# Performance work log

Hardware: AMD Instinct MI355X
Metric: run time of the kernel (lower is better)

The kernel has to match this reference:

```python
import math
import jax
import jax.numpy as jnp
from jax import lax
import numpy as np

D_MODEL = 1024
BATCH = 2
SEQ = 16384
DEPTH = 2

GRID_W = 64
CTX_LEN = 256

HY_WIDTH = D_MODEL // 4
NA_HEAD_DIM = 64
NA_WIDTH = D_MODEL // 2
NA_HEADS = NA_WIDTH // NA_HEAD_DIM
LRU_WIDTH = D_MODEL // 4
LRU_BLOCKS = 4
MIX_WIDTH = HY_WIDTH + NA_WIDTH + LRU_WIDTH
IN_WIDTH = 3 * HY_WIDTH + 3 * NA_WIDTH + 2 * LRU_WIDTH

HY_ORDER = 2
HY_SHORT_CONV = 3
HY_BANDS = 16
HY_EMB = 2 * HY_BANDS + 1
HY_FILTER_HIDDEN = 64
HY_FAST_DECAY = 0.3
HY_SLOW_DECAY = 1.5
HY_DECAY_TARGET = 1e-2

NA_WIN_ROWS = 8
NA_WIN_COLS = 16
NA_COL_BLOCK = 16
NA_KEY_COLS = 32

LRU_CONV = 4
LRU_C = 8.0

D_FF = -(-8 * D_MODEL // (3 * 256)) * 256
RMS_EPS = 1e-6
NEG_INF = -1e30


def rmsnorm(x, g):
    xf = x.astype(jnp.float32)
    y = xf * lax.rsqrt(jnp.mean(xf * xf, axis=-1, keepdims=True) + RMS_EPS)
    return (y * g.astype(jnp.float32)).astype(x.dtype)


def modulation(cond, w, b):
    m = jax.nn.silu(cond) @ w + b
    return jnp.split(m, 6, axis=-1)


def conv_centred(x, w, b):
    K = w.shape[0]
    L = x.shape[1]
    pl = K // 2
    pr = K - 1 - pl
    xp = jnp.pad(x, ((0, 0), (pl, pr), (0, 0)))
    y = b
    for k in range(K):
        y = y + w[k] * xp[:, k:k + L]
    return y


def hyena_filters(L, f_w1, f_b1, f_w2, f_b2, f_w3, f_freq):
    t = jnp.arange(L, dtype=jnp.float32) / L
    bands = jnp.arange(1, HY_BANDS + 1, dtype=jnp.float32)
    ang = 2.0 * math.pi * t[:, None] * bands[None, :]
    z = jnp.concatenate([t[:, None], jnp.cos(ang), jnp.sin(ang)], axis=-1)
    h = jnp.sin(f_freq[0] * (z @ f_w1 + f_b1))
    h = jnp.sin(f_freq[1] * (h @ f_w2 + f_b2))
    k = (h @ f_w3).astype(jnp.float32).reshape(L, HY_ORDER, 2, HY_WIDTH)
    deltas = jnp.abs(jnp.linspace(math.log(HY_DECAY_TARGET) / HY_FAST_DECAY,
                                  math.log(HY_DECAY_TARGET) / HY_SLOW_DECAY,
                                  HY_WIDTH, dtype=jnp.float32))
    k = k * jnp.exp(-t[:, None, None, None] * deltas)
    kf = k[:, :, 0]
    kb = k[:, :, 1]
    k_circ = jnp.concatenate([kf, jnp.zeros_like(kf[:1]), kb[:0:-1]], axis=0)
    k_circ = k_circ / jnp.sum(jnp.abs(k_circ), axis=0, keepdims=True)
    return jnp.fft.rfft(k_circ, axis=0)


def fft_conv(u, k_f):
    L = u.shape[1]
    U = jnp.fft.rfft(u, n=2 * L, axis=1)
    return jnp.fft.irfft(U * k_f[None], n=2 * L, axis=1)[:, :L]


def hyena_mixer(p, conv_w, conv_b, filt, hy_bias):
    L = p.shape[1]
    u = conv_centred(p, conv_w, conv_b).astype(jnp.float32)
    v, x1, x2 = jnp.split(u, 3, axis=-1)
    k_f = hyena_filters(L, *filt)
    z = v
    for n, gate in enumerate((x1, x2)):
        z = gate * (fft_conv(z, k_f[:, n]) + hy_bias[n].astype(jnp.float32) * z)
    return z


def na_static(grid_w):
    n_cb = grid_w // NA_COL_BLOCK
    qc = np.arange(grid_w).reshape(n_cb, NA_COL_BLOCK)
    kc0 = np.clip(np.arange(n_cb) * NA_COL_BLOCK - NA_WIN_COLS // 2, 0, grid_w - NA_KEY_COLS)
    kc = kc0[:, None] + np.arange(NA_KEY_COLS)[None, :]
    start = np.clip(qc - NA_WIN_COLS // 2, 0, grid_w - NA_WIN_COLS)
    valid = (kc[:, None, :] >= start[:, :, None]) & (kc[:, None, :] < start[:, :, None] + NA_WIN_COLS)
    dc = np.clip(kc[:, None, :] - qc[:, :, None], -(NA_WIN_COLS - 1), NA_WIN_COLS - 1) + NA_WIN_COLS - 1
    return kc, valid, dc


def na_latent(q, k, v, k_ctx, v_ctx, rpb, rows):
    B, L, H, dh = q.shape
    kr = min(NA_WIN_ROWS, rows)
    kc, valid, dc = na_static(GRID_W)
    n_cb = kc.shape[0]
    n_loc = kr * NA_KEY_COLS
    scale = dh ** -0.5
    valid = jnp.asarray(valid)[:, :, None, :]
    qg = q.reshape(B, rows, n_cb, NA_COL_BLOCK, H, dh).transpose(1, 0, 4, 2, 3, 5)
    kg = k.reshape(B, rows, GRID_W, H, dh).transpose(0, 3, 1, 2, 4)
    vg = v.reshape(B, rows, GRID_W, H, dh).transpose(0, 3, 1, 2, 4)
    kcx = k_ctx.transpose(0, 2, 1, 3)
    vcx = v_ctx.transpose(0, 2, 1, 3)

    def row_step(args):
        q_r, r = args
        rs = jnp.clip(r - kr // 2, 0, rows - kr)
        k_blk = lax.dynamic_slice_in_dim(kg, rs, kr, axis=2)[:, :, :, kc]
        v_blk = lax.dynamic_slice_in_dim(vg, rs, kr, axis=2)[:, :, :, kc]
        s_loc = jnp.einsum('bhnqd,bhrnkd->bhnqrk', q_r, k_blk).astype(jnp.float32) * scale
        dr = rs + jnp.arange(kr) - r + NA_WIN_ROWS - 1
        bias = rpb[:, dr][:, :, dc].transpose(0, 2, 3, 1, 4)
        s_loc = jnp.where(valid, s_loc + bias[None].astype(jnp.float32), NEG_INF)
        s_ctx = jnp.einsum('bhnqd,bhcd->bhnqc', q_r, kcx).astype(jnp.float32) * scale
        s = jnp.concatenate([s_loc.reshape(B, H, n_cb, NA_COL_BLOCK, n_loc), s_ctx], axis=-1)
        p = jax.nn.softmax(s, axis=-1)
        p_loc = p[..., :n_loc].reshape(B, H, n_cb, NA_COL_BLOCK, kr, NA_KEY_COLS).astype(v.dtype)
        p_ctx = p[..., n_loc:].astype(v.dtype)
        return (jnp.einsum('bhnqrk,bhrnkd->bhnqd', p_loc, v_blk)
                + jnp.einsum('bhnqc,bhcd->bhnqd', p_ctx, vcx))

    o = lax.map(row_step, (qg, jnp.arange(rows)))
    return o.transpose(1, 0, 3, 4, 2, 5).reshape(B, L, H * dh)


def attn_ctx(q, k, v):
    B, Lc, H, dh = q.shape
    s = jnp.einsum('bqhd,bkhd->bhqk', q, k).astype(jnp.float32) * (dh ** -0.5)
    p = jax.nn.softmax(s, axis=-1).astype(v.dtype)
    return jnp.einsum('bhqk,bkhd->bqhd', p, v).reshape(B, Lc, H * dh)


def linear_scan(a, b, h0, reverse):
    idx = -1 if reverse else 0
    b = b.at[:, idx].add(a[:, idx] * h0)

    def combine(e1, e2):
        a1, b1 = e1
        a2, b2 = e2
        return a1 * a2, a2 * b1 + b2

    _, h = lax.associative_scan(combine, (a, b), reverse=reverse, axis=1)
    return h


def rglru_coeffs(u, wa, ba, wi, bi, lam):
    B, L, C = u.shape
    ub = u.reshape(B, L, LRU_BLOCKS, C // LRU_BLOCKS)
    r = jax.nn.sigmoid(jnp.einsum('blnc,ncd->blnd', ub, wa.astype(jnp.float32)).reshape(B, L, C) + ba)
    i = jax.nn.sigmoid(jnp.einsum('blnc,ncd->blnd', ub, wi.astype(jnp.float32)).reshape(B, L, C) + bi)
    log_a = -LRU_C * r * jax.nn.softplus(-lam.astype(jnp.float32))
    a = jnp.exp(log_a)
    b = jnp.sqrt(-jnp.expm1(2.0 * log_a)) * (i * u)
    return a, b


def lru_mixer(p, pc, conv_w, conv_b, wa, ba, wi, bi, lam, with_ctx_out):
    xr, xg = jnp.split(p, 2, axis=-1)
    xr_c, xg_c = jnp.split(pc, 2, axis=-1)
    u = conv_centred(xr, conv_w, conv_b).astype(jnp.float32)
    u_c = conv_centred(xr_c, conv_w, conv_b).astype(jnp.float32)
    h_lat = 0.0
    h_ctx = 0.0
    for d, rev in enumerate((False, True)):
        a_c, b_c = rglru_coeffs(u_c, wa[d], ba[d], wi[d], bi[d], lam[d])
        hc = linear_scan(a_c, b_c, jnp.zeros_like(b_c[:, 0]), rev)
        h_end = hc[:, 0] if rev else hc[:, -1]
        a_l, b_l = rglru_coeffs(u, wa[d], ba[d], wi[d], bi[d], lam[d])
        h_lat = h_lat + linear_scan(a_l, b_l, h_end, rev)
        h_ctx = h_ctx + hc
    y = (h_lat * jax.nn.gelu(xg.astype(jnp.float32))).astype(p.dtype)
    if not with_ctx_out:
        return y, None
    yc = (h_ctx * jax.nn.gelu(xg_c.astype(jnp.float32))).astype(p.dtype)
    return y, yc


def mixer(h, hc, rows, with_ctx_out, w_in, w_out, hy_conv_w, hy_conv_b, hy_filt, hy_bias, na_rpb, lru_params):
    B, L, _ = h.shape
    Lc = hc.shape[1]
    s1 = 3 * HY_WIDTH
    s2 = s1 + 3 * NA_WIDTH
    p = h @ w_in
    pc = hc @ w_in
    y_hy = hyena_mixer(p[..., :s1], hy_conv_w, hy_conv_b, hy_filt, hy_bias).astype(h.dtype)
    qkv = p[..., s1:s2].reshape(B, L, 3, NA_HEADS, NA_HEAD_DIM)
    qkv_c = pc[..., s1:s2].reshape(B, Lc, 3, NA_HEADS, NA_HEAD_DIM)
    y_na = na_latent(qkv[:, :, 0], qkv[:, :, 1], qkv[:, :, 2], qkv_c[:, :, 1], qkv_c[:, :, 2], na_rpb, rows)
    y_lru, yc_lru = lru_mixer(p[..., s2:], pc[..., s2:], *lru_params, with_ctx_out)
    y = jnp.concatenate([y_hy, y_na, y_lru], axis=-1) @ w_out
    if not with_ctx_out:
        return y, None
    yc_hy = hyena_mixer(pc[..., :s1], hy_conv_w, hy_conv_b, hy_filt, hy_bias).astype(hc.dtype)
    yc_na = attn_ctx(qkv_c[:, :, 0], qkv_c[:, :, 1], qkv_c[:, :, 2])
    yc = jnp.concatenate([yc_hy, yc_na, yc_lru], axis=-1) @ w_out
    return y, yc


def swiglu(h, w_gu, w_down):
    g, u = jnp.split(h @ w_gu, 2, axis=-1)
    return (jax.nn.silu(g) * u) @ w_down


def setup_inputs(seed: int = 0) -> dict:
    key = jax.random.key(seed)
    ks = jax.random.split(key, 32)
    f32 = jnp.float32
    D = D_MODEL
    blk = LRU_WIDTH // LRU_BLOCKS

    def nrm(i, shape, scale):
        return scale * jax.random.normal(ks[i], shape, f32)

    a8 = jax.random.uniform(ks[28], (DEPTH, 2, LRU_WIDTH), f32, 0.9, 0.999)
    a_base = a8 ** (1.0 / LRU_C)
    lru_lam = jnp.log(a_base) - jnp.log1p(-a_base)
    return {
        'x': nrm(0, (BATCH, SEQ, D), 1.0),
        'c': nrm(1, (BATCH, D), 1.0),
        'ctx': nrm(2, (BATCH, CTX_LEN, D), 1.0),
        'c_ctx': nrm(3, (D,), 1.0),
        'ada_w': nrm(4, (DEPTH, D, 6 * D), D ** -0.5),
        'ada_b': nrm(5, (DEPTH, 6 * D), 0.02),
        'g_mix_pre': 1.0 + nrm(6, (DEPTH, D), 0.02),
        'g_mix_post': 1.0 + nrm(7, (DEPTH, D), 0.02),
        'g_ffn_pre': 1.0 + nrm(8, (DEPTH, D), 0.02),
        'g_ffn_post': 1.0 + nrm(9, (DEPTH, D), 0.02),
        'w_in': nrm(10, (DEPTH, D, IN_WIDTH), D ** -0.5),
# ... rest of the reference not shown
```

## Files before the change

### kernel.hip

```cpp
#include <hip/hip_runtime.h>
#include <cstdio>
#include <cstdint>
#include <cmath>

#define LAS __attribute__((address_space(3)))
typedef unsigned short bf16_t;
typedef short bf16x8 __attribute__((ext_vector_type(8)));
typedef float f32x4 __attribute__((ext_vector_type(4)));
typedef float f32x2 __attribute__((ext_vector_type(2)));
typedef unsigned u32x4 __attribute__((ext_vector_type(4)));
typedef unsigned u32x2 __attribute__((ext_vector_type(2)));

constexpr int D = 1024, NB = 2, SEQ = 16384, DEPTH = 2, GRIDW = 64, GROWS = 256, CTXL = 256;
constexpr int NLAT = NB * SEQ, NCTX = NB * CTXL, MT = NLAT + NCTX;
constexpr int HYW = 256, NAW = 512, NHEAD = 8, DH = 64, LRW = 256, INW = 2816, DFF = 2816;
constexpr int NPTV = 1280;
constexpr int NQKL = 1536;
constexpr int FPOS = SEQ + CTXL;

constexpr size_t MiB = 1u << 20;
constexpr size_t WS_CTL = 0;
constexpr size_t WS_WIN = 1 * MiB, WS_WOUT = 12 * MiB, WS_WGU = 16 * MiB, WS_WDN = 38 * MiB;
constexpr size_t WS_MOD = 49 * MiB;
constexpr size_t WS_XC = 50 * MiB;
constexpr size_t WS_H2 = 52 * MiB;
constexpr size_t WS_KN = 61 * MiB;
constexpr size_t WS_H = 64 * MiB;
constexpr size_t WS_Y = 129 * MiB;
constexpr size_t WS_PTV = 194 * MiB;
constexpr size_t WS_QKL = WS_PTV + (size_t)NPTV * MT * 2;
constexpr size_t WS_ACT = WS_PTV;
constexpr size_t WS_YMIX = 373 * MiB;
constexpr size_t WS_KF = 438 * MiB;
constexpr size_t WS_KFC = 502 * MiB;
constexpr size_t WS_AGG = 504 * MiB;
constexpr size_t WS_LW = 62 * MiB;
constexpr size_t WS_END = 508 * MiB;
constexpr size_t WS_HF = WS_H, WS_HR = WS_H + (size_t)MT * LRW * 4;
constexpr size_t WS_Z1 = WS_Y;
static_assert(WS_QKL + (size_t)MT * NQKL * 2 <= WS_YMIX && WS_ACT + (size_t)MT * DFF * 2 <= WS_YMIX, "ws map");
static_assert(WS_HR + (size_t)MT * LRW * 4 <= WS_Y && WS_Z1 + (size_t)256 * 2 * SEQ * 4 <= WS_PTV, "ws map");

__device__ __forceinline__ int opaque_i(int v) { asm volatile("" : "+v"(v)); return v; }
__device__ __forceinline__ unsigned f2bf(float f) { unsigned u = __float_as_uint(f); return (u + 0x7fffu + ((u >> 16) & 1u)) >> 16; }
__device__ __forceinline__ unsigned pk2(float lo, float hi) { return f2bf(lo) | (f2bf(hi) << 16); }
__device__ __forceinline__ float bf2f(unsigned h) { return __uint_as_float(h << 16); }
__device__ __forceinline__ float wave_sum(float v) {
#pragma unroll
    for (int o = 1; o < 64; o <<= 1) v += __shfl_xor(v, o);
    return v;
}
__device__ __forceinline__ float wave_max(float v) {
#pragma unroll
    for (int o = 1; o < 64; o <<= 1) v = fmaxf(v, __shfl_xor(v, o));
    return v;
}
__device__ __forceinline__ float silu_f(float g) { return g * __builtin_amdgcn_rcpf(1.0f + __builtin_amdgcn_exp2f(-1.44269504089f * g)); }
__device__ __forceinline__ float sigmoid_f(float g) { return 1.0f / (1.0f + expf(-g)); }
__device__ __forceinline__ float gelu_tanh(float x) { const float u = 0.7978845608028654f * (x + 0.044715f * x * x * x); return 0.5f * x * (1.0f + tanhf(u)); }

namespace pg8 {
constexpr int BM = 256, BK = 64, HALF = 128, HTB = HALF * BK * 2, STAGE_BYTES = 8 * HTB;
#ifndef MK_WGM
#define MK_WGM 8
#endif
constexpr int WGM = MK_WGM;
__host__ __device__ __forceinline__ int lds_byte(int r, int c) { const int st = (r >> 4) * 2 + (c >> 5), rr = r & 15, cc = c & 31, ob = rr * 64 + cc * 2; return st * 1024 + (ob ^ (((ob >> 9) & 1) << 5)); }
__host__ __device__ __forceinline__ void stage_rc(int b, int& R, int& C) { const int st = b / 1024, sb = b % 1024, swz = sb ^ (((sb >> 9) & 1) << 5); R = (st >> 1) * 16 + swz / 64; C = (st & 1) * 32 + (swz % 64) / 2; }
__host__ __device__ __forceinline__ int perm32(int rho) { const int n = rho >> 4, i = rho & 15; return 8 * (i >> 2) + 4 * n + (i & 3); }

struct GSeg { const bf16_t* A; const bf16_t* B; bf16_t* C; int nM, nN, ldc, epi; };
struct GPhase { GSeg s0, s1; int n0, total, K, pad; };
struct Unit { const char* a; const char* b; bf16_t* C; int ldc, epi, pm, pn; };

struct Sched {
    GPhase ph; int G, c;
    __device__ __forceinline__ bool next(int i, Unit& u) const {
        const long L = (long)i * G + c; if (L >= ph.total) return false;
        int wgid = (int)L; { const int nwg = ph.total, q = nwg / 8, r = nwg % 8, xcd = wgid % 8, off = wgid / 8; wgid = (xcd < r ? xcd * (q + 1) : r * (q + 1) + (xcd - r) * q) + off; }
        const bool first = wgid < ph.n0; if (!first) wgid -= ph.n0;
        const bf16_t* A = first ? ph.s0.A : ph.s1.A; const bf16_t* B = first ? ph.s0.B : ph.s1.B; bf16_t* C = first ? ph.s0.C : ph.s1.C;
        const int nM = first ? ph.s0.nM : ph.s1.nM, nN = first ? ph.s0.nN : ph.s1.nN;
        u.ldc = first ? ph.s0.ldc : ph.s1.ldc; u.epi = first ? ph.s0.epi : ph.s1.epi; u.C = C;
        const int nig = WGM * nN, gid = wgid / nig, fm = gid * WGM, gsz = (nM - fm) < WGM ? (nM - fm) : WGM;
        u.pm = fm + ((wgid % nig) % gsz); u.pn = (wgid % nig) / gsz;
        u.a = (const char*)A + (size_t)u.pm * BM * ph.K * 2; u.b = (const char*)B + (size_t)u.pn * BM * ph.K * 2;
        return true;
    }
};
// ... 318 lines not shown
#pragma unroll
          for (int q = q0; q < q0 + 8; ++q) a[q] = conv3_lds((const LAS bf16_t*)lds, t0 + 512 * q, w0, w1, w2, wb);
          asm volatile("" ::: "memory"); }
      bar(); }
#pragma unroll 1
    for (int order = 0; order < 2; ++order) {
        const spec_t* Ke = KFc + (size_t)order * ostride; const spec_t* Ko = Ke + L;
        { const int t1 = opaque(tid);
#pragma unroll
          for (int q = 0; q < 32; ++q) { const unsigned zp = pg8::cvt_pk_bf16(a[q].x, a[q].y); Zs[t1 + 512 * q] = zp; X[p0 + 560 * q] = (f32x2){bf2f(zp & 0xffffu), bf2f(zp >> 16)}; } }
        bar();
#ifdef MK_HY_PM
        if (!(pm & 2))
#endif
        { fwd12(X, tid); pass3<1>(X, tid, const_cast<spec_t*>(Ke), 1.f); inv21(X, tid, a); }
        { const int t2 = opaque(tid);
#pragma unroll
          for (int q = 0; q < 32; ++q) Rs[t2 + 512 * q] = pg8::cvt_pk_bf16(a[q].x, a[q].y); }
        asm volatile("" ::: "memory");
        const int t3 = opaque(tid); const f32x2 base1 = expi(-(float)t3 * (1.0f / 16384.0f));
#pragma unroll
        for (int q = 0; q < 32; ++q) { const unsigned zp = Zs[t3 + 512 * q]; a[q] = (f32x2){bf2f(zp & 0xffffu), bf2f(zp >> 16)}; }
#pragma unroll
        for (int q = 0; q < 32; ++q) X[p0 + 560 * q] = cmul(a[q], wN(base1, q));
        bar();
#ifdef MK_HY_PM
        if (!(pm & 2))
#endif
        { fwd12(X, tid); pass3<1>(X, tid, const_cast<spec_t*>(Ko), 1.f); inv21(X, tid, a); }
        const int grow = (order == 0 ? 256 : 512) + c;
        const float g0 = cw[grow], g1 = cw[768 + grow], g2 = cw[1536 + grow], gb = cb[grow], hb = hbias[order * 256 + c];
        { const int t4 = opaque(tid); const f32x2 base2 = expi(-(float)t4 * (1.0f / 16384.0f));
#pragma unroll
          for (int q0 = 0; q0 < 32; q0 += 16) { unsigned r1p[16];
#pragma unroll
              for (int q = 0; q < 16; ++q) r1p[q] = Rs[t4 + 512 * (q0 + q)];
#pragma unroll
              for (int q = 0; q < 16; ++q) a[q0 + q] = (f32x2){bf2f(r1p[q] & 0xffffu), bf2f(r1p[q] >> 16)} + cmulc(a[q0 + q], wN(base2, q0 + q));
              asm volatile("" ::: "memory"); } }
        bar();
        stage_row(lds, PTV + (size_t)grow * MT, tid);
        bar();
        { const int t5 = opaque(tid);
#pragma unroll
          for (int q0 = 0; q0 < 32; q0 += 16) { unsigned zqp[16];
#pragma unroll
              for (int q = 0; q < 16; ++q) zqp[q] = Zs[t5 + 512 * (q0 + q)];
#pragma unroll
              for (int q = 0; q < 16; ++q) { const f32x2 gt = conv3_lds((const LAS bf16_t*)lds, t5 + 512 * (q0 + q), g0, g1, g2, gb);
                  a[q0 + q] = (f32x2){gt.x * (a[q0 + q].x * (1.0f / (float)N2) + hb * bf2f(zqp[q] & 0xffffu)), gt.y * (a[q0 + q].y * (1.0f / (float)N2) + hb * bf2f(zqp[q] >> 16))}; }
              asm volatile("" ::: "memory"); } }
        bar();
    }
#ifdef MK_HY_PM
    if (!(pm & 1))
#endif
    { bf16_t* yp = YMIX + (size_t)tid * D + c;
#pragma unroll
      for (int q = 0; q < 32; ++q) { { const unsigned pw_ = pg8::cvt_pk_bf16(a[q].x, a[q].y); yp[0] = (bf16_t)(pw_ & 0xffffu); yp[(size_t)SEQ * D] = (bf16_t)(pw_ >> 16); } yp += (size_t)512 * D; asm volatile("" : "+v"(yp)); } }
}
}

constexpr int MK_LDS_BYTES = 147456;
static_assert(fft::LDS_RED + 64 <= MK_LDS_BYTES, "LDS map");
namespace lru {
constexpr int TC = 64, NCH = 260, NSU = 130;
constexpr int RS = 264, RSB = RS * 2;
constexpr int XR_OFF = 0, XR_BYTES = (TC + 3) * RSB;
constexpr int XG_OFF = XR_OFF + XR_BYTES;
constexpr int HY_OFF = XG_OFF + TC * RSB;
constexpr int CW_OFF = HY_OFF + TC * RSB;
constexpr int CAR_OFF = CW_OFF + 5 * 1024;
constexpr int U_OFF = CAR_OFF + 4 * 1024;
constexpr int LDS_END = U_OFF + TC * RSB;
static_assert(LDS_END <= 147456 - 64 && (U_OFF % 16) == 0 && (XG_OFF % 16) == 0 && (HY_OFF % 16) == 0 && (CW_OFF % 16) == 0, "lru LDS map");
constexpr float LOG2E = 1.4426950408889634f;
struct Params {
    const bf16_t* QKL; const bf16_t* LW;
    const float *cw, *cb, *ba, *bi, *lam;
    f32x2* AGG;
    bf16_t* YMIX;
};
__device__ __forceinline__ int chunk_row0(int b, int k) { return k < 4 ? NLAT + b * CTXL + 64 * k : b * SEQ + 64 * (k - 4); }
__device__ __forceinline__ float fsig(float x) { return __builtin_amdgcn_rcpf(1.0f + __builtin_amdgcn_exp2f(-LOG2E * x)); }

struct LaneConst { int ch[2]; };
struct DirConst { bf16x8 Bf[2][2][2]; float ba[2], bi[2], sp2[2]; };
__device__ __forceinline__ void load_dir(const Params& P, int dir, int n, int hf, int l15, int kg, const LaneConst& lc, DirConst& dc) {
#pragma unroll
    for (int ty = 0; ty < 2; ++ty)
#pragma unroll
        for (int cc = 0; cc < 2; ++cc)
#pragma unroll
            for (int ks = 0; ks < 2; ++ks) dc.Bf[ty][cc][ks] = *(const bf16x8*)(P.LW + ((((size_t)dir * 4 + n) * 2 + ty) * 64 + 32 * hf + 16 * cc + l15) * 64 + 32 * ks + 8 * kg);
#pragma unroll
    for (int cc = 0; cc < 2; ++cc) { dc.ba[cc] = P.ba[dir * 256 + lc.ch[cc]]; dc.bi[cc] = P.bi[dir * 256 + lc.ch[cc]]; dc.sp2[cc] = -8.0f * LOG2E * log1pf(expf(-P.lam[dir * 256 + lc.ch[cc]])); }
}
template <bool FINAL, int DIR>
__device__ __forceinline__ void tile_dir(LAS unsigned char* lds, const LaneConst& lc, const DirConst& dc, int n, int lane, int ss, LAS bf16_t* Hs, float (&car)[2], float (&Pm)[2], float (&Qm)[2]) {
    const int l15 = lane & 15, kg = lane >> 4;
    const LAS bf16_t* UU = (const LAS bf16_t*)(lds + U_OFF);
    bf16x8 Af[2];
#pragma unroll
    for (int ks = 0; ks < 2; ++ks) Af[ks] = *(const LAS bf16x8*)(UU + (16 * ss + l15) * RS + 64 * n + 32 * ks + 8 * kg);
#pragma unroll
    for (int cc = 0; cc < 2; ++cc) {
        f32x4 ar = (f32x4){0.f, 0.f, 0.f, 0.f}, ai = ar;
        ar = __builtin_amdgcn_mfma_f32_16x16x32_bf16(Af[0], dc.Bf[0][cc][0], ar, 0, 0, 0); ar = __builtin_amdgcn_mfma_f32_16x16x32_bf16(Af[1], dc.Bf[0][cc][1], ar, 0, 0, 0);
        ai = __builtin_amdgcn_mfma_f32_16x16x32_bf16(Af[0], dc.Bf[1][cc][0], ai, 0, 0, 0); ai = __builtin_amdgcn_mfma_f32_16x16x32_bf16(Af[1], dc.Bf[1][cc][1], ai, 0, 0, 0);
        const int ch = lc.ch[cc];
        float av[4], bv[4];
#pragma unroll
// ... 244 lines not shown
    for (int g = 0; g < 4; ++g) { init_row(st[g]);
        load_q(P, b * SEQ + (r0 + 8 * ((g + 1) & 3) + w) * GRIDW + cq, h, lane, Qf[(g + 1) & 1]);
#pragma unroll 1
        for (int cc = 0; cc < 2; ++cc) {
#ifdef MK_NA_PM
            if (pm & 2) continue;
#endif
            chunk<false>(lds, st[g], Qf[g & 1], KC_OFF + cc * 128 * 128, 0, VC_OFF + cc * 4 * 4096, lane, 0, 0, 0); } }
    __syncthreads();
    for (int e = tid; e < 15 * 32; e += 512) { const int dr = e >> 5, dc = e & 31; *(LAS float*)(lds + RPB_OFF + e * 4) = dc < 31 ? P.rpb[(h * 15 + dr) * 31 + dc] * LOG2E : -1.0e30f; }
#pragma unroll
    for (int g = 0; g < 4; ++g) {
        const int rg0 = r0 + 8 * g, lo = max(rg0 - 4, 0), hi = min(rg0 + 10, GROWS - 1), nrows = hi - lo + 1;
        if (g > 0) __syncthreads();
        { const int wv = __builtin_amdgcn_readfirstlane(tid >> 6);
          for (int it = 0; it < nrows / 2; ++it) { const int e = (it * 8 + wv) * 64 + lane, key = e >> 3, kr = key >> 5, col = key & 31, c = (e & 7) ^ (key & 7);
              glds16(P.QKL + (size_t)(b * SEQ + (lo + kr) * GRIDW + kc0 + col) * NQKL + 512 + h * 64 + 8 * c, lds + KL_OFF + (it * 8 + wv) * 1024); }
          for (int it = 0; it < nrows / 2; ++it) { const int e = (it * 8 + wv) * 64 + lane, kr = e >> 8, d = (e >> 2) & 63, j8 = (e & 3) ^ ((d >> 2) & 3);
              glds16(P.VT + (size_t)(h * 64 + d) * MT + b * SEQ + (lo + kr) * GRIDW + kc0 + 8 * j8, lds + VL_OFF + (it * 8 + wv) * 1024); }
          if (nrows & 1) {
              const int it = nrows / 2;
              if (wv < 4) { const int e = (it * 8 + wv) * 64 + lane, key = e >> 3, kr = key >> 5, col = key & 31, c = (e & 7) ^ (key & 7);
                  glds16(P.QKL + (size_t)(b * SEQ + (lo + kr) * GRIDW + kc0 + col) * NQKL + 512 + h * 64 + 8 * c, lds + KL_OFF + (it * 8 + wv) * 1024);
                  const int e2 = e, kr2 = e2 >> 8, d = (e2 >> 2) & 63, j8 = (e2 & 3) ^ ((d >> 2) & 3);
                  glds16(P.VT + (size_t)(h * 64 + d) * MT + b * SEQ + (lo + kr2) * GRIDW + kc0 + 8 * j8, lds + VL_OFF + (it * 8 + wv) * 1024); } } }
        __syncthreads();
        const int r = rg0 + w, rs = min(max(r - 4, 0), GROWS - 8), row = b * SEQ + r * GRIDW + cq;
        if (g < 3) load_q(P, b * SEQ + (r0 + 8 * (g + 1) + w) * GRIDW + cq, h, lane, Qf[(g + 1) & 1]);
#pragma unroll 1
        for (int cc = 0; cc < 2; ++cc) { const int krel = rs - lo + 4 * cc;
#ifdef MK_NA_PM
            if (pm & 4) continue;
#endif
            chunk<true>(lds, st[g], Qf[g & 1], KL_OFF + krel * 32 * 128, 32 * 128, VL_OFF + krel * 4096, lane, cq, rs + 4 * cc - r + 7, kc0); }
        finish_row(P, st[g], row, h, lane);
    }
}
__device__ __forceinline__ void ctx_unit(LAS unsigned char* lds, const Params& P, int u) {
    const int b = u >> 4, h = (u >> 1) & 7, half = u & 1, tidc = opaque_i(threadIdx.x), lane = tidc & 63, w = tidc >> 6;
    __syncthreads();
    stage_ctx(lds, P, b, h);
    __syncthreads();
    RowState st; bf16x8 Qf[2]; init_row(st);
    const int row = NLAT + b * CTXL + 128 * half + 16 * w + (lane & 15);
    load_q(P, row, h, lane, Qf);
#pragma unroll 1
    for (int cc = 0; cc < 2; ++cc) chunk<false>(lds, st, Qf, KC_OFF + cc * 128 * 128, 0, VC_OFF + cc * 4 * 4096, lane, 0, 0, 0);
    finish_row(P, st, row, h, lane);
}
}

#include <hip/hip_cooperative_groups.h>
namespace cg = cooperative_groups;
constexpr int NPHASE = 2 + 8 * DEPTH;
constexpr int FEARLY = 496;

struct MKArgs { const float* in[31]; float* out; unsigned char* ws; int ph_lo, ph_hi; };

#define XB_TMO      128
#define XB_XCNT(j)  (256  + 64 * (j))
#define XB_XSUB(j)  (1280 + 64 * (j))
#define XB_XGEN(j)  (2304 + 64 * (j))
#define XB_TOP      3328
#define XB_TOPGEN   3392
#define XCD_BAR_WORDS 3456
#define XB_SPIN_CAP (1u << 22)

__device__ __forceinline__ unsigned xb_ld(unsigned* p)              { return __hip_atomic_load(p, __ATOMIC_RELAXED, __HIP_MEMORY_SCOPE_AGENT); }
__device__ __forceinline__ unsigned xb_add(unsigned* p, unsigned v) { return __hip_atomic_fetch_add(p, v, __ATOMIC_RELAXED, __HIP_MEMORY_SCOPE_AGENT); }
__device__ __forceinline__ unsigned xb_xcc_id() { return (unsigned)__builtin_amdgcn_s_getreg((3 << 11) | 20) & 0xFu; }
#define XB_SPIN(cond, bar) do { unsigned _sp = 0; while (cond) { __builtin_amdgcn_s_sleep(1); \
    if ((++_sp & 255u) == 0u) { if (xb_ld(&(bar)[XB_TMO])) break; if (_sp > XB_SPIN_CAP) { atomicAdd(&(bar)[XB_TMO], 1u); break; } } } } while (0)

struct XcdBarrier {
    unsigned* bar; unsigned x;
    volatile LAS unsigned* st;
};

__device__ __forceinline__ XcdBarrier xcd_barrier_post(unsigned* bar, volatile LAS unsigned* st) {
    XcdBarrier b; b.bar = bar; b.x = xb_xcc_id(); b.st = st;
    if (threadIdx.x == 0) (void)xb_add(&bar[XB_XCNT(b.x)], 1u);
    return b;
}
__device__ __forceinline__ void xcd_barrier_complete(unsigned* bar, unsigned x, unsigned& nloc, unsigned& nx) {
    const unsigned G = gridDim.x * gridDim.y * gridDim.z;
    unsigned sum, cnt, mine, sp = 0u;
    for (;;) {
        sum = 0u; cnt = 0u; mine = 0u;
#pragma unroll
        for (unsigned j = 0; j < 16; ++j) { const unsigned c = xb_ld(&bar[XB_XCNT(j)]); sum += c; cnt += (c > 0u) ? 1u : 0u; mine = (j == x) ? c : mine; }
        if (sum == G) break;
        __builtin_amdgcn_s_sleep(1);
        if ((++sp & 255u) == 0u) { if (xb_ld(&bar[XB_TMO])) break; if (sp > XB_SPIN_CAP) { atomicAdd(&bar[XB_TMO], 1u); break; } }
    }
    nloc = mine > 0u ? mine : 1u; nx = cnt > 0u ? cnt : 1u;
}

__device__ __forceinline__ void xcd_barrier(const XcdBarrier& b) {
    asm volatile("s_waitcnt vmcnt(0)" ::: "memory");
    __syncthreads();
    if (threadIdx.x == 0) {
        unsigned* bar = b.bar;
        __builtin_amdgcn_s_waitcnt(0);
        unsigned nloc = b.st[0], nx = b.st[1];
        if (nloc == 0u) { xcd_barrier_complete(bar, b.x, nloc, nx); b.st[0] = nloc; b.st[1] = nx; }
        const unsigned old = xb_add(&bar[XB_XSUB(b.x)], 1u);
        const unsigned gen = old / nloc;
// ... 156 lines not shown
                u32x2 w; w.x = pg8::cvt_pk_bf16(o[0], o[1]); w.y = pg8::cvt_pk_bf16(o[2], o[3]); *(u32x2*)(H + (size_t)(row0 + r) * D + col) = w; } }
    }
}
__device__ __forceinline__ void p_rowpass(const Ctx& c, const bf16_t* Y, const float* xin_lat, const float* xin_ctx, float* xout_lat, float* xout_ctx, const float* g_post, const float* modp, int gate_idx,
                                          const float* g_next, const float* modn, int nidx, bf16_t* H, int nrows) {
    LAS float* VA = (LAS float*)c.lds; LAS float* VB = VA + 3 * D; LAS float* VC = VB + 3 * D;
    __syncthreads();
    for (int i = c.tid; i < 3 * D; i += 512) { const int cd = i / D, col = i % D;
        VA[i] = modp[(size_t)cd * 6 * D + gate_idx * D + col] * g_post[col];
        if (g_next) { VB[i] = g_next[col] * (1.0f + modn[(size_t)cd * 6 * D + (nidx + 1) * D + col]); VC[i] = modn[(size_t)cd * 6 * D + nidx * D + col]; } }
    __syncthreads();
    const int lane = c.lane;
    constexpr int NR = 2;
    for (int row0 = NR * (c.bx * 8 + c.wave); row0 < nrows; row0 += NR * c.G * 8) {
        float y[NR][4][4]; f32x4 xv[NR][4]; float ss[NR]; int cond[NR]; float* xo[NR];
#pragma unroll
        for (int r = 0; r < NR; ++r) { ss[r] = 0.f; const int row = row0 + r; const bool isctx = row >= NLAT; cond[r] = isctx ? 2 : row / SEQ;
            const float* xi = isctx ? xin_ctx + (size_t)(row - NLAT) * D : xin_lat + (size_t)row * D;
            xo[r] = isctx ? xout_ctx + (size_t)(row - NLAT) * D : xout_lat + (size_t)row * D;
#pragma unroll
            for (int j = 0; j < 4; ++j) { const u32x2 w = __builtin_nontemporal_load((const u32x2*)(Y + (size_t)row * D + 4 * lane + 256 * j)); xv[r][j] = __builtin_nontemporal_load((const f32x4*)(xi + 4 * lane + 256 * j));
                y[r][j][0] = bf2f(w.x & 0xffffu); y[r][j][1] = bf2f(w.x >> 16); y[r][j][2] = bf2f(w.y & 0xffffu); y[r][j][3] = bf2f(w.y >> 16); } }
#pragma unroll
        for (int r = 0; r < NR; ++r)
#pragma unroll
            for (int j = 0; j < 4; ++j) ss[r] += y[r][j][0] * y[r][j][0] + y[r][j][1] * y[r][j][1] + y[r][j][2] * y[r][j][2] + y[r][j][3] * y[r][j][3];
#pragma unroll
        for (int o = 1; o < 64; o <<= 1) {
#pragma unroll
            for (int r = 0; r < NR; ++r) ss[r] += __shfl_xor(ss[r], o); }
        float s2[NR];
#pragma unroll
        for (int r = 0; r < NR; ++r) { s2[r] = 0.f; const float rinv = 1.0f / sqrtf(ss[r] * (1.0f / D) + 1e-6f);
#pragma unroll
            for (int j = 0; j < 4; ++j) { const int col = 4 * lane + 256 * j; const f32x4 av = *(const LAS f32x4*)(VA + cond[r] * D + col);
#pragma unroll
                for (int e = 0; e < 4; ++e) { xv[r][j][e] += av[e] * (y[r][j][e] * rinv); s2[r] += xv[r][j][e] * xv[r][j][e]; }
                __builtin_nontemporal_store(xv[r][j], (f32x4*)(xo[r] + col)); } }
        if (g_next) {
#pragma unroll
            for (int o = 1; o < 64; o <<= 1) {
#pragma unroll
                for (int r = 0; r < NR; ++r) s2[r] += __shfl_xor(s2[r], o); }
#pragma unroll
            for (int r = 0; r < NR; ++r) { const float r2 = 1.0f / sqrtf(s2[r] * (1.0f / D) + 1e-6f);
#pragma unroll
                for (int j = 0; j < 4; ++j) { const int col = 4 * lane + 256 * j; const f32x4 bv = *(const LAS f32x4*)(VB + cond[r] * D + col), cv = *(const LAS f32x4*)(VC + cond[r] * D + col);
                    u32x2 w; w.x = pg8::cvt_pk_bf16(xv[r][j][0] * r2 * bv[0] + cv[0], xv[r][j][1] * r2 * bv[1] + cv[1]); w.y = pg8::cvt_pk_bf16(xv[r][j][2] * r2 * bv[2] + cv[2], xv[r][j][3] * r2 * bv[3] + cv[3]);
                    *(u32x2*)(H + (size_t)(row0 + r) * D + col) = w; } }
        }
    }
    __syncthreads();
}
__device__ __forceinline__ float conv3_at(const bf16_t* rowp, int s, int Lseq, float w0, float w1, float w2, float bias) {
    float v = bias + w1 * bf2f(rowp[s]);
    if (s > 0) v += w0 * bf2f(rowp[s - 1]);
    if (s + 1 < Lseq) v += w2 * bf2f(rowp[s + 1]);
    return v;
}
__device__ __forceinline__ void hy_ctx_unit(const Ctx& cx, int c, const bf16_t* PTV, const float* KFC, const float* cw, const float* cb, const float* hbias, bf16_t* YMIX) {
    LAS float* zin = (LAS float*)cx.lds; LAS float* kc = zin + 512; LAS float* red = kc + 512;
    const int tid = cx.tid, b = tid >> 8, t = tid & 255, lane = tid & 63, wave = tid >> 6;
    const bf16_t* base = PTV + NLAT + b * CTXL;
    float zcur = conv3_at(base + (size_t)c * MT, t, CTXL, cw[c], cw[768 + c], cw[1536 + c], cb[c]);
    for (int order = 0; order < 2; ++order) {
        __syncthreads();
        zin[b * 256 + t] = zcur;
        const float* kf = KFC + (size_t)((order * 2 + 0) * 256 + c) * CTXL; const float* kb = KFC + (size_t)((order * 2 + 1) * 256 + c) * CTXL;
        float kv = 0.f; if (tid >= 1) { const int d = tid - 256; kv = d >= 0 ? kf[d] : kb[-d]; } kc[tid] = kv;
        const float s = wave_sum(fabsf(kv)); if (lane == 0) red[wave] = s;
        __syncthreads();
        float tot = 0.f;
#pragma unroll
        for (int i = 0; i < 8; ++i) tot += red[i];
        float acc = 0.f;
        for (int s2 = 0; s2 < 256; ++s2) acc += kc[t - s2 + 256] * zin[b * 256 + s2];
        const int grow = (order == 0 ? 256 : 512) + c;
        const float gate = conv3_at(base + (size_t)grow * MT, t, CTXL, cw[grow], cw[768 + grow], cw[1536 + grow], cb[grow]);
        zcur = gate * (acc / tot + hbias[order * 256 + c] * zcur);
    }
    YMIX[(size_t)(NLAT + b * CTXL + t) * D + c] = (bf16_t)f2bf(zcur);
    __syncthreads();
}
}

__global__ void __launch_bounds__(512, 2) mk_fwd(MKArgs a) {
    extern __shared__ __attribute__((aligned(16))) unsigned char lds_raw[];
    cg::grid_group grid = cg::this_grid();
    mk::Ctx c; c.lds = (LAS unsigned char*)lds_raw; c.tid = threadIdx.x; c.lane = c.tid & 63; c.wave = __builtin_amdgcn_readfirstlane(c.tid >> 6); c.G = gridDim.x; c.bx = blockIdx.x;
#define FRESH() do { c.tid = opaque_i(threadIdx.x); c.lane = c.tid & 63; c.wave = __builtin_amdgcn_readfirstlane(c.tid >> 6); } while (0)
    unsigned char* ws = a.ws; float* out = a.out;
    bf16_t* Win_t = (bf16_t*)(ws + WS_WIN); bf16_t* Wout_t = (bf16_t*)(ws + WS_WOUT); bf16_t* Wgu_t = (bf16_t*)(ws + WS_WGU); bf16_t* Wdn_t = (bf16_t*)(ws + WS_WDN);
    float* MOD = (float*)(ws + WS_MOD); float* XC = (float*)(ws + WS_XC);
    bf16_t* H = (bf16_t*)(ws + WS_H); bf16_t* Y = (bf16_t*)(ws + WS_Y); bf16_t* PTV = (bf16_t*)(ws + WS_PTV); bf16_t* QKL = (bf16_t*)(ws + WS_QKL); bf16_t* ACT = (bf16_t*)(ws + WS_ACT);
    bf16_t* YMIX = (bf16_t*)(ws + WS_YMIX); fft::spec_t* KFS = (fft::spec_t*)(ws + WS_H); f32x2* HSCR = (f32x2*)(ws + WS_KF);
    const int lo = a.ph_lo, hi = a.ph_hi;
    unsigned* barw = (unsigned*)(ws + WS_CTL);
    if (lo > hi) grid.sync();
    if (c.tid < 16) ((LAS unsigned*)(c.lds + MK_LDS_BYTES - 64))[c.tid] = 0u;
    __syncthreads();
    XcdBarrier xbar; xbar.bar = barw; xbar.x = 0; xbar.st = (volatile LAS unsigned*)(c.lds + MK_LDS_BYTES - 64);
    if (hi - lo > 1) xbar = xcd_barrier_post(barw, (volatile LAS unsigned*)(c.lds + MK_LDS_BYTES - 64));
    pg8::Epi E;
#define IN(k) (lo <= (k) && (k) < hi)
#define SEAM(k) do { if (IN(k) && IN((k) + 1)) xcd_barrier(xbar); } while (0)
#ifndef MK_DUP
#define MK_DUP 0
#endif
#ifndef MK_DUP2
#define MK_DUP2 0
#endif
#ifndef MK_DUPN
#define MK_DUPN 1
#endif
#define REP2(b) for (int rep2_ = 0; rep2_ <= (int)((l == 1) && (((unsigned)(MK_DUP2) >> (b)) & 1u)) * MK_DUPN; ++rep2_)
#define REP(k) for (int rep_ = 0; rep_ <= (int)(((unsigned)(MK_DUP) >> (k)) & 1u); ++rep_)
    if (IN(0)) REP(0) { FRESH(); mk::p_weights(c, a); __syncthreads(); mk::p_mod(c, a, 0, DEPTH); mk::p_filt_h2(c, a, 0, (c.G == 256) ? 1 : DEPTH); }
    SEAM(0);
#ifdef MK_XSYNC
    if (lo == 0 && hi == NPHASE) for (int i_ = 0; i_ < MK_XSYNC; ++i_) xcd_barrier(xbar);
#endif
    if (IN(1)) REP(1) { FRESH();
#pragma unroll 1
        for (int stg = 0; stg < 2; ++stg) { if ((stg ^ ((c.bx >> 3) & 1)) == 0) mk::p_rownorm0(c, a); else mk::p_filt_k(c, a, 0, true); } }
    SEAM(1);
#pragma unroll 1
    for (int l = 0; l < DEPTH; ++l) {
        const int pb = 2 + 8 * l; const bool lastl = (l == DEPTH - 1);
        const float* modl = MOD + (size_t)l * 3 * 6 * D;
        const int nrows = lastl ? NLAT : MT;
        if (IN(pb + 0)) REP(pb + 0) {
            pg8::Sched S; const bf16_t* W = Win_t + (size_t)l * INW * D;
            const bf16_t* Hin = (l == 0) ? H : YMIX;
            S.ph.s0 = pg8::GSeg{W, Hin, PTV, NPTV / 256, MT / 256, MT, 0}; S.ph.s1 = pg8::GSeg{Hin, W + (size_t)NPTV * D, QKL, MT / 256, NQKL / 256, NQKL, 0};
            S.ph.n0 = (NPTV / 256) * (MT / 256); S.ph.total = S.ph.n0 + (MT / 256) * (NQKL / 256); S.ph.K = D; S.ph.pad = 0; S.G = c.G; S.c = c.bx;
            pg8::gemm_phase(c.lds, S, E);
            if (l == 0 && c.G == 256) { FRESH(); mk::p_weights_late(c, a, 150, WI_IN, WI_LAYER); }
        }
        SEAM(pb + 0);
        if (IN(pb + 1)) REP(pb + 1) {
            const bf16_t* KF = (const bf16_t*)(ws + WS_KF);
            const int rot = (c.bx >> 3) % 3;
#pragma unroll 1
            for (int stg = 0; stg < 3; ++stg) { const int which = (stg + rot) % 3;
                __syncthreads();
                if (which == 0) {
                    REP2(0) for (int u = (l == 0 || c.G != 256) ? c.bx : (c.bx >= 16 ? FEARLY + c.bx - 16 : 512); u < 512; u += c.G)     { const int order = u >> 8, ch = u & 255;
                        fft::filter_unit(c.lds, KF + (size_t)((order * 2 + 0) * 256 + ch) * SEQ, KF + (size_t)((order * 2 + 1) * 256 + ch) * SEQ, KFS + ((size_t)order * 256 + ch) * 2 * SEQ); }
                } else if (which == 1) {
                    na::Params np{QKL, PTV + (size_t)768 * MT, a.in[21] + (size_t)l * 8 * 15 * 31, YMIX}; const int nunits = lastl ? 512 : 544;
                    REP2(1) { for (int u = c.bx; u < 512; u += c.G) na::latent_unit(c.lds, np, u
#ifdef MK_NA_PM
                            , (rep2_ < (int)((l == 1) && ((MK_DUP2 >> 1) & 1u)) * MK_DUPN) ? MK_NA_PM : 0
#endif
                            );
                        if (nunits > 512) for (int u = c.bx - 8; u >= 0 && u < 32; u += c.G) na::ctx_unit(c.lds, np, u); }
                } else {
                    lru::Params lp{QKL, (const bf16_t*)(ws + WS_LW) + (size_t)l * 2 * 4 * 2 * 64 * 64, a.in[22] + (size_t)l * 4 * 256, a.in[23] + (size_t)l * 256, a.in[25] + (size_t)l * 512, a.in[27] + (size_t)l * 512,
                                    a.in[28] + (size_t)l * 512, (f32x2*)(ws + WS_AGG), YMIX};
                    REP2(2) for (int su = c.bx; su < 264; su += c.G) lru::super_unit<false>(c.lds, lp, su);
                }
            }
            if (!lastl) { __syncthreads(); FRESH();
                for (int u = c.bx; u < 256; u += c.G) mk::hy_ctx_unit(c, u, PTV, (const float*)(ws + WS_KFC), a.in[12] + (size_t)l * 3 * 768, a.in[13] + (size_t)l * 768, a.in[20] + (size_t)l * 512, YMIX); }
        }
        SEAM(pb + 1);
        if (IN(pb + 2)) REP(pb + 2) {
            unsigned* Zs = (unsigned*)HSCR + (size_t)c.bx * SEQ; unsigned* Rs = (unsigned*)HSCR + (size_t)(256 + c.bx) * SEQ;
#pragma unroll 1
            for (int stg = 0; stg < 2; ++stg) { const int which = stg ^ ((c.bx >> 3) & 1);
                __syncthreads();
                if (which == 0) {
                    REP2(3) for (int u = c.bx; u < 256; u += c.G) { const int ch = (c.G == 256) ? (u & 7) * 32 + (u >> 3) : u;
                        fft::hyena_unit(c.lds, ch, PTV, KFS + (size_t)ch * 2 * SEQ, (size_t)256 * 2 * SEQ, a.in[12] + (size_t)l * 3 * 768, a.in[13] + (size_t)l * 768, a.in[20] + (size_t)l * 512, Zs, Rs, YMIX
#ifdef MK_HY_PM
                            , (rep2_ < (int)((l == 1) && ((MK_DUP2 >> 3) & 1u)) * MK_DUPN) ? MK_HY_PM : 0
#endif
                            ); }
                } else {
                    lru::Params lp{QKL, (const bf16_t*)(ws + WS_LW) + (size_t)l * 2 * 4 * 2 * 64 * 64, a.in[22] + (size_t)l * 4 * 256, a.in[23] + (size_t)l * 256, a.in[25] + (size_t)l * 512, a.in[27] + (size_t)l * 512,
                                    a.in[28] + (size_t)l * 512, (f32x2*)(ws + WS_AGG), YMIX};
                    REP2(4) for (int su = c.bx; su < (lastl ? 256 : 264); su += c.G) lru::super_unit<true>(c.lds, lp, su);
                }
            }
        }
        SEAM(pb + 2);
        if (IN(pb + 3)) REP(pb + 3) {
            pg8::Sched S; const int nMt = (lastl ? NLAT : MT) / 256; S.ph.s0 = pg8::GSeg{YMIX, Wout_t + (size_t)l * D * D, Y, nMt, D / 256, D, 0}; S.ph.s1 = S.ph.s0; S.ph.n0 = S.ph.total = nMt * (D / 256); S.ph.K = D; S.ph.pad = 0; S.G = c.G; S.c = c.bx;
            pg8::gemm_phase(c.lds, S, E);
            if (l == 0 && c.G == 256) { FRESH(); mk::p_weights_late(c, a, 8, WI_LAYER, DEPTH * WI_LAYER); __syncthreads(); mk::p_filt_h2(c, a, 1, DEPTH, 8); }
        }
        SEAM(pb + 3);
        if (IN(pb + 4)) { FRESH();
#ifdef MK_DUP_RP
            if (l == 1) mk::p_rowpass(c, YMIX, a.in[0], XC, (float*)(ws + WS_PTV), (float*)(ws + WS_PTV) + (size_t)NLAT * D, a.in[7] + (size_t)l * D, modl, 2, a.in[8] + (size_t)l * D, modl, 3, (bf16_t*)(ws + WS_KF), NLAT);
#endif
            mk::p_rowpass(c, Y, l == 0 ? a.in[0] : out, l == 0 ? a.in[2] : XC, out, XC, a.in[7] + (size_t)l * D, modl, 2, a.in[8] + (size_t)l * D, modl, 3, H, nrows);
            if (!lastl && c.G != 256) mk::p_filt_k(c, a, l + 1, false);
        }
        SEAM(pb + 4);
        if (IN(pb + 5)) REP(pb + 5) {
            pg8::Sched S; const int nMt = (lastl ? NLAT : MT) / 256; S.ph.s0 = pg8::GSeg{H, Wgu_t + (size_t)l * 2 * DFF * D, ACT, nMt, 2 * DFF / 256, DFF, 1}; S.ph.s1 = S.ph.s0; S.ph.n0 = S.ph.total = nMt * (2 * DFF / 256); S.ph.K = D; S.ph.pad = 0; S.G = c.G; S.c = c.bx;
            pg8::gemm_phase(c.lds, S, E);
            if (!lastl && c.G == 256) { FRESH(); mk::p_filt_k(c, a, l + 1, false, 44); }
        }
        SEAM(pb + 5);
        if (IN(pb + 6)) REP(pb + 6) {
            pg8::Sched S; const int nMt = (lastl ? NLAT : MT) / 256; S.ph.s0 = pg8::GSeg{ACT, Wdn_t + (size_t)l * D * DFF, Y, nMt, D / 256, D, 0}; S.ph.s1 = S.ph.s0; S.ph.n0 = S.ph.total = nMt * (D / 256); S.ph.K = DFF; S.ph.pad = 0; S.G = c.G; S.c = c.bx;
            pg8::gemm_phase(c.lds, S, E);
            if (!lastl && c.G == 256 && c.bx >= 8) {
                const bf16_t* KF = (const bf16_t*)(ws + WS_KF);
                for (int u = 2 * (c.bx - 8); u < 2 * (c.bx - 8) + 2; ++u) { const int order = u >> 8, ch = u & 255;
                    fft::filter_unit(c.lds, KF + (size_t)((order * 2 + 0) * 256 + ch) * SEQ, KF + (size_t)((order * 2 + 1) * 256 + ch) * SEQ, KFS + ((size_t)order * 256 + ch) * 2 * SEQ); }
            }
        }
        SEAM(pb + 6);
        if (IN(pb + 7)) { FRESH();
            mk::p_rowpass(c, Y, out, XC, out, XC, a.in[9] + (size_t)l * D, modl, 5, lastl ? (const float*)nullptr : a.in[6] + (size_t)(l + 1) * D, lastl ? modl : modl + 3 * 6 * D, 0, YMIX, nrows);
        }
        SEAM(pb + 7);
    }
#undef IN
#undef SEAM
#undef REP
#undef REP2
}

#ifndef MK_N_LAUNCHES
#define MK_N_LAUNCHES 1
#endif
extern "C" void kernel_launch(void* const* d_in, const int* in_sizes, int n_in, void* d_out, int out_size, void* d_ws, size_t ws_size, hipStream_t stream) {
    static int grid = 0;
    if (grid == 0) {
        if (n_in != 31 || in_sizes[0] != NLAT * D || out_size != NLAT * D || ws_size < WS_END) { fprintf(stderr, "kernel_launch: unexpected shapes (n_in %d, in0 %d, out %d, ws %zu)\n", n_in, n_in > 0 ? in_sizes[0] : -1, out_size, ws_size); grid = -1; return; }
        if (hipFuncSetAttribute((const void*)mk_fwd, hipFuncAttributeMaxDynamicSharedMemorySize, MK_LDS_BYTES) != hipSuccess) { fprintf(stderr, "kernel_launch: hipFuncSetAttribute failed\n"); grid = -1; return; }
        int dev = 0, cus = 0, per_cu = 0;
        hipGetDevice(&dev); hipDeviceGetAttribute(&cus, hipDeviceAttributeMultiprocessorCount, dev);
        hipOccupancyMaxActiveBlocksPerMultiprocessor(&per_cu, (const void*)mk_fwd, 512, MK_LDS_BYTES);
        if (per_cu < 1) { fprintf(stderr, "kernel_launch: occupancy query says %d workgroups per CU\n", per_cu); per_cu = 1; }
        grid = cus * per_cu; if (grid > 256) grid = 256;
        (void)hipGetLastError();
    }
    if (grid < 0) return;
    MKArgs a{};
    for (int i = 0; i < 31; ++i) a.in[i] = (const float*)d_in[i];
    a.out = (float*)d_out; a.ws = (unsigned char*)d_ws;
    if (MK_N_LAUNCHES == 1) {
        a.ph_lo = 0; a.ph_hi = NPHASE;
        if (hipMemsetAsync((char*)d_ws + WS_CTL, 0, XCD_BAR_WORDS * 4, stream) != hipSuccess) { fprintf(stderr, "kernel_launch: hipMemsetAsync of the barrier words failed\n"); return; }
        void* args[] = {&a};
        const hipError_t e = hipLaunchCooperativeKernel((const void*)mk_fwd, dim3(grid), dim3(512), args, MK_LDS_BYTES, stream);
        if (e != hipSuccess) fprintf(stderr, "kernel_launch: cooperative launch failed: %s (grid %d)\n", hipGetErrorString(e), grid);
    } else {
        for (int p = 0; p < NPHASE; ++p) { a.ph_lo = p; a.ph_hi = p + 1; hipLaunchKernelGGL(mk_fwd, dim3(grid), dim3(512), MK_LDS_BYTES, stream, a); }
    }
}
```

Measured before the change: 2.804 ms.

## Write Hyena output channel-major, then transpose to token-major alongside the LRU scan

The Hyena FFT unit now writes its per-channel output contiguously into a new channel-major scratch buffer instead of scattering 2-byte stores at row stride D into the token-major mixer buffer. A new phase transposes that buffer through LDS into token-major rows using 16-byte stores. This transpose shares a stage with the LRU super-units. The point is to remove uncoalesced global stores from the Hyena phase. The cost is an extra grid-wide barrier per layer, an extra read and write of the Hyena output, and the loss of the earlier overlap between Hyena and LRU work in one phase.

```diff
diff --git a/kernel.hip b/kernel.hip
--- a/kernel.hip
+++ b/kernel.hip
@@ -35,6 +35,7 @@
 constexpr size_t WS_KFC = 502 * MiB;
 constexpr size_t WS_AGG = 504 * MiB;
 constexpr size_t WS_LW = 62 * MiB;
+constexpr size_t WS_YHT = 470 * MiB;
 constexpr size_t WS_END = 508 * MiB;
 constexpr size_t WS_HF = WS_H, WS_HR = WS_H + (size_t)MT * LRW * 4;
 constexpr size_t WS_Z1 = WS_Y;
@@ -459,12 +460,9 @@
               asm volatile("" ::: "memory"); } }
         bar();
     }
-#ifdef MK_HY_PM
-    if (!(pm & 1))
-#endif
-    { bf16_t* yp = YMIX + (size_t)tid * D + c;
-#pragma unroll
-      for (int q = 0; q < 32; ++q) { { const unsigned pw_ = pg8::cvt_pk_bf16(a[q].x, a[q].y); yp[0] = (bf16_t)(pw_ & 0xffffu); yp[(size_t)SEQ * D] = (bf16_t)(pw_ >> 16); } yp += (size_t)512 * D; asm volatile("" : "+v"(yp)); } }
+    { bf16_t* yp = YMIX + (size_t)c * MT + tid;
+#pragma unroll
+      for (int q = 0; q < 32; ++q) { const unsigned pw_ = pg8::cvt_pk_bf16(a[q].x, a[q].y); yp[0] = (bf16_t)(pw_ & 0xffffu); yp[SEQ] = (bf16_t)(pw_ >> 16); yp += 512; asm volatile("" : "+v"(yp)); } }
 }
 }
 
@@ -815,7 +813,7 @@
 
 #include <hip/hip_cooperative_groups.h>
 namespace cg = cooperative_groups;
-constexpr int NPHASE = 2 + 8 * DEPTH;
+constexpr int NPHASE = 2 + 9 * DEPTH;
 constexpr int FEARLY = 496;
 
 struct MKArgs { const float* in[31]; float* out; unsigned char* ws; int ph_lo, ph_hi; };
@@ -1078,6 +1076,27 @@
     }
     __syncthreads();
 }
+__device__ __forceinline__ void p_hy_transpose(const Ctx& c, const bf16_t* YHT, bf16_t* YMIX) {
+    constexpr int PITCH = 272;
+    for (int item = c.bx; item < NLAT / 128; item += c.G) {
+        const int tok0 = item * 128;
+        __syncthreads();
+        { u32x4 v[8];
+#pragma unroll
+          for (int i = 0; i < 8; ++i) { const int e = c.tid + 512 * i, ch = e >> 4, pc = e & 15; v[i] = *(const u32x4*)(YHT + (size_t)ch * MT + tok0 + 8 * pc); }
+#pragma unroll
+          for (int i = 0; i < 8; ++i) { const int e = c.tid + 512 * i, ch = e >> 4, pc = e & 15; *(LAS u32x4*)(c.lds + ch * PITCH + pc * 16) = v[i]; } }
+        __syncthreads();
+        const int tok = c.tid >> 2, qt = c.tid & 3;
+#pragma unroll
+        for (int s8 = 0; s8 < 8; ++s8) { const int ch0 = 64 * qt + 8 * s8; unsigned h[8];
+#pragma unroll
+            for (int j = 0; j < 8; ++j) h[j] = *(const LAS bf16_t*)(c.lds + (ch0 + j) * PITCH + tok * 2);
+            u32x4 o; o.x = h[0] | (h[1] << 16); o.y = h[2] | (h[3] << 16); o.z = h[4] | (h[5] << 16); o.w = h[6] | (h[7] << 16);
+            *(u32x4*)(YMIX + (size_t)(tok0 + tok) * D + ch0) = o; }
+    }
+    __syncthreads();
+}
 __device__ __forceinline__ float conv3_at(const bf16_t* rowp, int s, int Lseq, float w0, float w1, float w2, float bias) {
     float v = bias + w1 * bf2f(rowp[s]);
     if (s > 0) v += w0 * bf2f(rowp[s - 1]);
@@ -1152,7 +1171,7 @@
     SEAM(1);
 #pragma unroll 1
     for (int l = 0; l < DEPTH; ++l) {
-        const int pb = 2 + 8 * l; const bool lastl = (l == DEPTH - 1);
+        const int pb = 2 + 9 * l; const bool lastl = (l == DEPTH - 1);
         const float* modl = MOD + (size_t)l * 3 * 6 * D;
         const int nrows = lastl ? NLAT : MT;
         if (IN(pb + 0)) REP(pb + 0) {
@@ -1193,45 +1212,44 @@
         SEAM(pb + 1);
         if (IN(pb + 2)) REP(pb + 2) {
             unsigned* Zs = (unsigned*)HSCR + (size_t)c.bx * SEQ; unsigned* Rs = (unsigned*)HSCR + (size_t)(256 + c.bx) * SEQ;
+            REP2(3) for (int u = c.bx; u < 256; u += c.G) { const int ch = (c.G == 256) ? (u & 7) * 32 + (u >> 3) : u;
+                fft::hyena_unit(c.lds, ch, PTV, KFS + (size_t)ch * 2 * SEQ, (size_t)256 * 2 * SEQ, a.in[12] + (size_t)l * 3 * 768, a.in[13] + (size_t)l * 768, a.in[20] + (size_t)l * 512, Zs, Rs, (bf16_t*)(ws + WS_YHT)); }
+        }
+        SEAM(pb + 2);
+        if (IN(pb + 3)) REP(pb + 3) {
 #pragma unroll 1
             for (int stg = 0; stg < 2; ++stg) { const int which = stg ^ ((c.bx >> 3) & 1);
                 __syncthreads();
-                if (which == 0) {
-                    REP2(3) for (int u = c.bx; u < 256; u += c.G) { const int ch = (c.G == 256) ? (u & 7) * 32 + (u >> 3) : u;
-                        fft::hyena_unit(c.lds, ch, PTV, KFS + (size_t)ch * 2 * SEQ, (size_t)256 * 2 * SEQ, a.in[12] + (size_t)l * 3 * 768, a.in[13] + (size_t)l * 768, a.in[20] + (size_t)l * 512, Zs, Rs, YMIX
-#ifdef MK_HY_PM
-                            , (rep2_ < (int)((l == 1) && ((MK_DUP2 >> 3) & 1u)) * MK_DUPN) ? MK_HY_PM : 0
-#endif
-                            ); }
-                } else {
+                if (which == 0) { FRESH(); mk::p_hy_transpose(c, (const bf16_t*)(ws + WS_YHT), YMIX); }
+                else {
                     lru::Params lp{QKL, (const bf16_t*)(ws + WS_LW) + (size_t)l * 2 * 4 * 2 * 64 * 64, a.in[22] + (size_t)l * 4 * 256, a.in[23] + (size_t)l * 256, a.in[25] + (size_t)l * 512, a.in[27] + (size_t)l * 512,
                                     a.in[28] + (size_t)l * 512, (f32x2*)(ws + WS_AGG), YMIX};
                     REP2(4) for (int su = c.bx; su < (lastl ? 256 : 264); su += c.G) lru::super_unit<true>(c.lds, lp, su);
                 }
             }
         }
-        SEAM(pb + 2);
-        if (IN(pb + 3)) REP(pb + 3) {
+        SEAM(pb + 3);
+        if (IN(pb + 4)) REP(pb + 4) {
             pg8::Sched S; const int nMt = (lastl ? NLAT : MT) / 256; S.ph.s0 = pg8::GSeg{YMIX, Wout_t + (size_t)l * D * D, Y, nMt, D / 256, D, 0}; S.ph.s1 = S.ph.s0; S.ph.n0 = S.ph.total = nMt * (D / 256); S.ph.K = D; S.ph.pad = 0; S.G = c.G; S.c = c.bx;
             pg8::gemm_phase(c.lds, S, E);
             if (l == 0 && c.G == 256) { FRESH(); mk::p_weights_late(c, a, 8, WI_LAYER, DEPTH * WI_LAYER); __syncthreads(); mk::p_filt_h2(c, a, 1, DEPTH, 8); }
         }
-        SEAM(pb + 3);
-        if (IN(pb + 4)) { FRESH();
+        SEAM(pb + 4);
+        if (IN(pb + 5)) { FRESH();
 #ifdef MK_DUP_RP
             if (l == 1) mk::p_rowpass(c, YMIX, a.in[0], XC, (float*)(ws + WS_PTV), (float*)(ws + WS_PTV) + (size_t)NLAT * D, a.in[7] + (size_t)l * D, modl, 2, a.in[8] + (size_t)l * D, modl, 3, (bf16_t*)(ws + WS_KF), NLAT);
 #endif
             mk::p_rowpass(c, Y, l == 0 ? a.in[0] : out, l == 0 ? a.in[2] : XC, out, XC, a.in[7] + (size_t)l * D, modl, 2, a.in[8] + (size_t)l * D, modl, 3, H, nrows);
             if (!lastl && c.G != 256) mk::p_filt_k(c, a, l + 1, false);
         }
-        SEAM(pb + 4);
-        if (IN(pb + 5)) REP(pb + 5) {
+        SEAM(pb + 5);
+        if (IN(pb + 6)) REP(pb + 6) {
             pg8::Sched S; const int nMt = (lastl ? NLAT : MT) / 256; S.ph.s0 = pg8::GSeg{H, Wgu_t + (size_t)l * 2 * DFF * D, ACT, nMt, 2 * DFF / 256, DFF, 1}; S.ph.s1 = S.ph.s0; S.ph.n0 = S.ph.total = nMt * (2 * DFF / 256); S.ph.K = D; S.ph.pad = 0; S.G = c.G; S.c = c.bx;
             pg8::gemm_phase(c.lds, S, E);
             if (!lastl && c.G == 256) { FRESH(); mk::p_filt_k(c, a, l + 1, false, 44); }
         }
-        SEAM(pb + 5);
-        if (IN(pb + 6)) REP(pb + 6) {
+        SEAM(pb + 6);
+        if (IN(pb + 7)) REP(pb + 7) {
             pg8::Sched S; const int nMt = (lastl ? NLAT : MT) / 256; S.ph.s0 = pg8::GSeg{ACT, Wdn_t + (size_t)l * D * DFF, Y, nMt, D / 256, D, 0}; S.ph.s1 = S.ph.s0; S.ph.n0 = S.ph.total = nMt * (D / 256); S.ph.K = DFF; S.ph.pad = 0; S.G = c.G; S.c = c.bx;
             pg8::gemm_phase(c.lds, S, E);
             if (!lastl && c.G == 256 && c.bx >= 8) {
@@ -1240,11 +1258,11 @@
                     fft::filter_unit(c.lds, KF + (size_t)((order * 2 + 0) * 256 + ch) * SEQ, KF + (size_t)((order * 2 + 1) * 256 + ch) * SEQ, KFS + ((size_t)order * 256 + ch) * 2 * SEQ); }
             }
         }
-        SEAM(pb + 6);
-        if (IN(pb + 7)) { FRESH();
+        SEAM(pb + 7);
+        if (IN(pb + 8)) { FRESH();
             mk::p_rowpass(c, Y, out, XC, out, XC, a.in[9] + (size_t)l * D, modl, 5, lastl ? (const float*)nullptr : a.in[6] + (size_t)(l + 1) * D, lastl ? modl : modl + 3 * 6 * D, 0, YMIX, nrows);
         }
-        SEAM(pb + 7);
+        SEAM(pb + 8);
     }
 #undef IN
 #undef SEAM
```

New measurement: 2.768 ms. No clear change (-1.3%).
